# Kernel optimization log

Measured on AMD Instinct MI355X. Metric: run time of the kernel, lower is better.

Reference implementation:

```python
"""Hybrid streaming-encoder trunk: DEPTH layers, each a single sandwich-normalised mixer sub-layer
with two parallel head groups (Hymba-style) sharing one combined input projection and one output
projection:
  group A (512 ch, 8 heads x 64): short gated convolution  y_A = B * causal_conv_w3(C * h)
  group B (512 ch, 4 channel groups x 128): multi-scale trailing mean pooling (windows 2,4,8,16)
           minus identity, per-group linear map, per-channel scale
Each branch is widened Mamba-style with a SiLU gate path of its own width.

Inputs:  x (BATCH, SEQ, D_MODEL) float32 plus per-layer parameters stacked over DEPTH.
Output:  (BATCH, SEQ, D_MODEL) residual stream after DEPTH layers.
"""
import jax, jax.numpy as jnp
from jax import lax

D_MODEL = 1024
BATCH = 2
SEQ = 8192
DEPTH = 2

MIX_WIDTH = D_MODEL
CONV_WIDTH_CH = MIX_WIDTH // 2
CONV_K = 3
POOL_WIDTH_CH = MIX_WIDTH - CONV_WIDTH_CH
POOL_WINDOWS = (2, 4, 8, 16)
N_POOL_GROUPS = len(POOL_WINDOWS)
POOL_GC = POOL_WIDTH_CH // N_POOL_GROUPS
IN_COLS = 4 * CONV_WIDTH_CH + 2 * POOL_WIDTH_CH
RMS_EPS = 1e-6


def rmsnorm(x, g):
    xf = x.astype(jnp.float32)
    inv = lax.rsqrt(jnp.mean(xf * xf, axis=-1, keepdims=True) + RMS_EPS)
    return (xf * inv).astype(x.dtype) * g


def causal_depthwise_conv3(v, w, b):
    S = v.shape[1]
    vp = jnp.pad(v, ((0, 0), (CONV_K - 1, 0), (0, 0)))
    y = w[0] * vp[:, 0:S] + w[1] * vp[:, 1:S + 1] + w[2] * vp[:, 2:S + 2]
    return y + b


def multiscale_pool(u, w_pool, scale):
    Bz, S, C = u.shape
    uf = u.astype(jnp.float32)
    cs = jnp.cumsum(uf, axis=1)
    count_pos = jnp.arange(1, S + 1, dtype=jnp.float32)[None, :, None]
    outs = []
    for g, w in enumerate(POOL_WINDOWS):
        sl = slice(g * POOL_GC, (g + 1) * POOL_GC)
        csg = cs[..., sl]
        prev = jnp.pad(csg, ((0, 0), (w, 0), (0, 0)))[:, :S]
        mean = (csg - prev) / jnp.minimum(count_pos, float(w))
        outs.append(mean - uf[..., sl])
    p = jnp.concatenate(outs, axis=-1).astype(u.dtype).reshape(Bz, S, N_POOL_GROUPS, POOL_GC)
    y = jnp.einsum('bsgc,gcd->bsgd', p, w_pool).reshape(Bz, S, C)
    return y * scale


def setup_inputs(seed: int = 0) -> dict:
    key = jax.random.key(seed)
    ks = jax.random.split(key, 10)
    f32 = jnp.float32
    x = jax.random.normal(ks[0], (BATCH, SEQ, D_MODEL), f32)
    pre_norm = 1.0 + 0.05 * jax.random.normal(ks[1], (DEPTH, D_MODEL), f32)
    w_in = jax.random.normal(ks[2], (DEPTH, D_MODEL, IN_COLS), f32) * D_MODEL ** -0.5
    conv_w = jax.random.normal(ks[3], (DEPTH, CONV_K, CONV_WIDTH_CH), f32) * CONV_K ** -0.5
    conv_b = 0.02 * jax.random.normal(ks[4], (DEPTH, CONV_WIDTH_CH), f32)
    w_pool = jax.random.normal(ks[5], (DEPTH, N_POOL_GROUPS, POOL_GC, POOL_GC), f32) * POOL_GC ** -0.5
    pool_scale = 1.0 + 0.05 * jax.random.normal(ks[6], (DEPTH, POOL_WIDTH_CH), f32)
    w_out = jax.random.normal(ks[7], (DEPTH, MIX_WIDTH, D_MODEL), f32) * MIX_WIDTH ** -0.5
    post_norm = 1.0 + 0.05 * jax.random.normal(ks[8], (DEPTH, D_MODEL), f32)
    return {"x": x, "pre_norm": pre_norm, "w_in": w_in, "conv_w": conv_w, "conv_b": conv_b,
            "w_pool": w_pool, "pool_scale": pool_scale, "w_out": w_out, "post_norm": post_norm}


def reference(x, pre_norm, w_in, conv_w, conv_b, w_pool, pool_scale, w_out, post_norm):
    A = CONV_WIDTH_CH
    P = POOL_WIDTH_CH
    for l in range(DEPTH):
        hn = rmsnorm(x, pre_norm[l])
        proj = jnp.einsum('bsd,dc->bsc', hn, w_in[l])
        b_a = proj[..., 0:A]
        c_a = proj[..., A:2 * A]
        h_a = proj[..., 2 * A:3 * A]
        z_a = proj[..., 3 * A:4 * A]
        u_b = proj[..., 4 * A:4 * A + P]
        z_b = proj[..., 4 * A + P:4 * A + 2 * P]
        y_a = b_a * causal_depthwise_conv3(c_a * h_a, conv_w[l], conv_b[l])
        y_a = y_a * jax.nn.silu(z_a)
        y_b = multiscale_pool(u_b, w_pool[l], pool_scale[l]) * jax.nn.silu(z_b)
        y = jnp.concatenate([y_a, y_b], axis=-1)
        out = jnp.einsum('bsc,cd->bsd', y, w_out[l])
        x = x + rmsnorm(out, post_norm[l])
    return x
```

## Files before the change

kernel.hip:

```cpp
#include <hip/hip_runtime.h>
#include <cstdio>
#include <cstdint>
#ifndef MK_QUAD
#define MK_QUAD 1
#endif
namespace pg8 {
#define PG8_LAS __attribute__((address_space(3)))
typedef unsigned short bf16_t;
typedef short bf16x8 __attribute__((ext_vector_type(8)));
typedef float f32x4 __attribute__((ext_vector_type(4)));
typedef unsigned u32x4 __attribute__((ext_vector_type(4)));
constexpr int BM = 256, BK = 64, HALF = 128, HTB = HALF * BK * 2  , STAGE_BYTES = 8 * HTB, NXCD = 8, WGM = 8;

__host__ __device__ __forceinline__ int lds_byte(int r, int c) { const int st = (r >> 4) * 2 + (c >> 5), rr = r & 15, cc = c & 31, ob = rr * 64 + cc * 2; return st * 1024 + (ob ^ (((ob >> 9) & 1) << 5)); }
__host__ __device__ __forceinline__ void stage_rc(int b, int& R, int& C) { const int st = b / 1024, sb = b % 1024, swz = sb ^ (((sb >> 9) & 1) << 5); R = (st >> 1) * 16 + swz / 64; C = (st & 1) * 32 + (swz % 64) / 2; }
__host__ __device__ __forceinline__ int perm32(int rho) { const int n = rho >> 4, i = rho & 15; return 8 * (i >> 2) + 4 * n + (i & 3); }

struct Unit { int pm, pn; };
struct Gemm { const bf16_t* A; const bf16_t* Bt; int M, N, K; };

struct StaticOrder {
    int nM, nN, nwg, G, c;
    __host__ __device__ __forceinline__ void init(int M, int N, int G_, int c_) { nM = M / BM; nN = N / BM; nwg = nM * nN; G = G_; c = c_; }
    __host__ __device__ __forceinline__ bool next(int i, Unit& u) const {
// ... 50 lines not shown
template <int W> __device__ __forceinline__ u32x4 mixB_blockT(const f32x4 (&cu)[2], const f32x4 (&pq)[2], const f32x4 (&sg)[2], float rc, float maskf) {
    float o[8];
#pragma unroll
    for (int e = 0; e < 8; ++e) {
        const float uv = cu[e >> 2][e & 3];
        float s = uv + shl_zero<1>(uv); if (W >= 4) s += shl_zero<2>(s); if (W >= 8) s += shl_zero<4>(s); if (W >= 16) s += shl_zero<8>(s);
        s = fmaf(row_ror<W - 1>(pq[e >> 2][e & 3]), maskf, s);
        o[e] = (s * rc - uv) * sg[e >> 2][e & 3];
    }
    u32x4 wv; wv.x = cvt_pk_bf16(o[0], o[1]); wv.y = cvt_pk_bf16(o[2], o[3]); wv.z = cvt_pk_bf16(o[4], o[5]); wv.w = cvt_pk_bf16(o[6], o[7]); return wv;
}
__device__ __forceinline__ void st_sc1_f32x4(float* p, const f32x4& v) {
    __hip_atomic_store((unsigned long long*)p, ((unsigned long long)__float_as_uint(v[1]) << 32) | __float_as_uint(v[0]), __ATOMIC_RELAXED, __HIP_MEMORY_SCOPE_AGENT);
    __hip_atomic_store((unsigned long long*)p + 1, ((unsigned long long)__float_as_uint(v[3]) << 32) | __float_as_uint(v[2]), __ATOMIC_RELAXED, __HIP_MEMORY_SCOPE_AGENT);
}
__device__ __forceinline__ void st_pay_u32x2(void* p, const u32x2& v) {
    *(u32x2*)p = v;
}
__device__ __forceinline__ void st_pay_u32x4(void* p, const u32x4& v) {
    *(u32x4*)p = v;
}
__device__ __forceinline__ void st_pay_f32(float* p, float v) {
    *p = v;
}
__device__ __forceinline__ f32x4 ld_sc1_f32x4(const float* p) {
    const unsigned long long a = __hip_atomic_load((unsigned long long*)p, __ATOMIC_RELAXED, __HIP_MEMORY_SCOPE_AGENT), b = __hip_atomic_load((unsigned long long*)p + 1, __ATOMIC_RELAXED, __HIP_MEMORY_SCOPE_AGENT);
    return (f32x4){__uint_as_float((unsigned)a), __uint_as_float((unsigned)(a >> 32)), __uint_as_float((unsigned)b), __uint_as_float((unsigned)(b >> 32))};
}

struct EpiMix {
    static constexpr bool PERM = false, AFTER_DRAIN = false;
    bf16_t* Y; const float* ssqp; const float* convw; const float* convb; const float* pscale;
    float* halo; unsigned* flags; unsigned* tmo; unsigned epoch;
    __device__ __forceinline__ void wait_flag(const Unit& u, int lane) const {
        unsigned sp = 0; unsigned* fl = flags + ((u.pm - 1) * 12 + u.pn) * 16; const unsigned want = 4u;
        while ((unsigned)__builtin_amdgcn_readfirstlane(__hip_atomic_load(fl, __ATOMIC_RELAXED, __HIP_MEMORY_SCOPE_AGENT)) < want) { __builtin_amdgcn_s_sleep(1);
            if (++sp > (1u << 20)) { if (lane == 0) __hip_atomic_store(tmo, 0x500u | (unsigned)u.pn, __ATOMIC_RELAXED, __HIP_MEMORY_SCOPE_AGENT); break; } }
    }
    __device__ __forceinline__ f32x4 pre_issue(const Unit& u) const { f32x4 p = {0.f, 0.f, 0.f, 0.f}; if (threadIdx.x < 256) p = *(const f32x4*)(ssqp + (size_t)(u.pm * BM + threadIdx.x) * 4); return p; }
    __device__ __forceinline__ void pre_finish(const Unit& u, const f32x4& p, PG8_LAS unsigned char* lds) const {
        PG8_LAS float* INV = (PG8_LAS float*)(lds + EPI_INV_OFF); volatile PG8_LAS unsigned* KEY = (volatile PG8_LAS unsigned*)(lds + EPI_MISC_OFF + 64);
        if (threadIdx.x < 256) INV[threadIdx.x] = rsqrtf(((p[0] + p[1]) + (p[2] + p[3])) * (1.0f / 1024.0f) + 1e-6f);
        if (threadIdx.x == 0) KEY[0] = (epoch << 16) | (unsigned)u.pm;
        asm volatile("s_waitcnt lgkmcnt(0)" ::: "memory");
    }
    __device__ __forceinline__ u32x4 b_block(int g, const f32x4 (&cu)[2], const f32x4 (&pu)[2], const f32x4 (&sg)[2], float rc, int fr) const {
        f32x4 q[2]; u32x4 r;
        if (g == 0) { lead_sums<2>(pu, q); r = mixB_blockT<2>(cu, q, sg, rc, fr < 1 ? 1.0f : 0.0f); }
        else if (g == 1) { lead_sums<4>(pu, q); r = mixB_blockT<4>(cu, q, sg, rc, fr < 3 ? 1.0f : 0.0f); }
        else if (g == 2) { lead_sums<8>(pu, q); r = mixB_blockT<8>(cu, q, sg, rc, fr < 7 ? 1.0f : 0.0f); }
        else { lead_sums<16>(pu, q); r = mixB_blockT<16>(cu, q, sg, rc, fr < 15 ? 1.0f : 0.0f); }
        return r;
    }
    __device__ __forceinline__ void operator()(f32x4 (&acc)[2][2][4][2], const Unit& u, int wr, int wc, int fr, int fq, PG8_LAS unsigned char* lds, int wid, int lane) const {
        asm volatile("" : "+v"(fr), "+v"(fq), "+v"(lane));
        PG8_LAS float* HB = (PG8_LAS float*)(lds + EPI_HB_OFF);
        PG8_LAS float* INV = (PG8_LAS float*)(lds + EPI_INV_OFF);
        volatile PG8_LAS unsigned* KEY = (volatile PG8_LAS unsigned*)(lds + EPI_MISC_OFF + 64);
        const unsigned key = (epoch << 16) | (unsigned)u.pm;
        if (KEY[0] != key) {
            const int t = threadIdx.x;
            if (t < 256) { const f32x4 p = *(const f32x4*)(ssqp + (size_t)(u.pm * BM + t) * 4); INV[t] = rsqrtf(((p[0] + p[1]) + (p[2] + p[3])) * (1.0f / 1024.0f) + 1e-6f); }
            asm volatile("s_waitcnt lgkmcnt(0)" ::: "memory"); __builtin_amdgcn_s_barrier(); asm volatile("" ::: "memory");
            if (t == 0) KEY[0] = key;
        }
        const int rl = wr * 64 + fr, row0 = u.pm * BM + rl;
        const bool need = (u.pm & 31) != 0;
        float* halo_out = halo + (size_t)(u.pn * 64 + u.pm) * HALO_TILE;
        const float* halo_in = halo_out - HALO_TILE;
        unsigned* myflag = flags + (u.pm * 12 + u.pn) * 16;
        float inv[2][4];
#pragma unroll
        for (int ai = 0; ai < 2; ++ai)
#pragma unroll
            for (int m = 0; m < 4; ++m) inv[ai][m] = INV[rl + ai * HALF + m * 16];
        const f32x4 zero = {0.f, 0.f, 0.f, 0.f};
        if (u.pn < 8) {
            const int chl = 16 * wc + 4 * fq, chg = 64 * u.pn + chl;
            const f32x4 w0 = *(const f32x4*)(convw + chg), w1 = *(const f32x4*)(convw + 512 + chg), w2 = *(const f32x4*)(convw + 1024 + chg), cb = *(const f32x4*)(convb + chg);
            if (wr == 1 && fr >= 14) { const float s = inv[1][3]; st_sc1_f32x4(halo_out + fr * 128 + chl, (acc[1][0][3][1] * s) * (acc[1][1][3][0] * s)); }
#pragma unroll
            for (int ai = 0; ai < 2; ++ai)
#pragma unroll
                for (int m = 0; m < 4; ++m) { const float s = inv[ai][m]; const f32x4 b = acc[ai][0][m][0] * s, c = acc[ai][0][m][1] * s, h = acc[ai][1][m][0] * s, z = acc[ai][1][m][1] * s; f32x4 g;
#pragma unroll
                    for (int j = 0; j < 4; ++j) g[j] = b[j] * silu_f(z[j]);
                    acc[ai][0][m][0] = g; acc[ai][0][m][1] = c * h; }
            if (fr >= 14) {
                *(PG8_LAS f32x4*)(HB + (wr * 16 + fr) * HBS + chl) = acc[0][0][3][1];
                if (wr == 0) *(PG8_LAS f32x4*)(HB + (32 + fr) * HBS + chl) = acc[1][0][3][1];
            }
            asm volatile("s_waitcnt lgkmcnt(0)" ::: "memory"); __builtin_amdgcn_s_barrier(); asm volatile("" ::: "memory");
            if (wr == 1) { asm volatile("s_waitcnt vmcnt(0)" ::: "memory"); if (lane == 0) __hip_atomic_fetch_add(myflag, 1u, __ATOMIC_RELAXED, __HIP_MEMORY_SCOPE_AGENT); }
            u32x2 o[2][4];
            { const f32x4 pv = (fr >= 14) ? *(const PG8_LAS f32x4*)(HB + ((1 + wr) * 16 + fr) * HBS + chl) : zero;
              o[1][0] = mixA_block(acc[1][0][0][0], acc[1][0][0][1], pv, w0, w1, w2, cb); }
#pragma unroll
            for (int m = 1; m < 4; ++m) o[1][m] = mixA_block(acc[1][0][m][0], acc[1][0][m][1], acc[1][0][m - 1][1], w0, w1, w2, cb);
            f32x4 pvg = zero;
            if (wr == 1) { if (fr >= 14) pvg = *(const PG8_LAS f32x4*)(HB + fr * HBS + chl); }
            else if (need) { wait_flag(u, lane); if (fr >= 14) pvg = ld_sc1_f32x4(halo_in + fr * 128 + chl); }
#pragma unroll
            for (int m = 1; m < 4; ++m) o[0][m] = mixA_block(acc[0][0][m][0], acc[0][0][m][1], acc[0][0][m - 1][1], w0, w1, w2, cb);
            o[0][0] = mixA_block(acc[0][0][0][0], acc[0][0][0][1], pvg, w0, w1, w2, cb);
            bf16_t* yp = Y + (size_t)row0 * 1024 + chg;
#pragma unroll
            for (int ai = 0; ai < 2; ++ai)
#pragma unroll
                for (int m = 0; m < 4; ++m) st_pay_u32x2(yp + (size_t)(ai * HALF + 16 * m) * 1024, o[ai][m]);
        } else {
            const int g = u.pn - 8, dl = 32 * wc + 8 * fq;
            const f32x4 sc0 = *(const f32x4*)(pscale + 128 * g + dl), sc1 = *(const f32x4*)(pscale + 128 * g + dl + 4);
            if (wr == 1) { const float s = inv[1][3]; st_sc1_f32x4(halo_out + fr * 128 + dl, acc[1][0][3][0] * s); st_sc1_f32x4(halo_out + fr * 128 + dl + 4, acc[1][0][3][1] * s); }
#pragma unroll
            for (int ai = 0; ai < 2; ++ai)
#pragma unroll
                for (int m = 0; m < 4; ++m) { const float s = inv[ai][m];
#pragma unroll
                    for (int n = 0; n < 2; ++n) { const f32x4 uu = acc[ai][0][m][n] * s, z = acc[ai][1][m][n] * s; f32x4 sg;
#pragma unroll
                        for (int j = 0; j < 4; ++j) sg[j] = (n ? sc1[j] : sc0[j]) * silu_f(z[j]);
                        acc[ai][0][m][n] = uu; acc[ai][1][m][n] = sg; } }
#pragma unroll
            for (int n = 0; n < 2; ++n) {
                *(PG8_LAS f32x4*)(HB + (wr * 16 + fr) * HBS + dl + 4 * n) = acc[0][0][3][n];
                if (wr == 0) *(PG8_LAS f32x4*)(HB + (32 + fr) * HBS + dl + 4 * n) = acc[1][0][3][n];
            }
            asm volatile("s_waitcnt lgkmcnt(0)" ::: "memory"); __builtin_amdgcn_s_barrier(); asm volatile("" ::: "memory");
            if (wr == 1) { asm volatile("s_waitcnt vmcnt(0)" ::: "memory"); if (lane == 0) __hip_atomic_fetch_add(myflag, 1u, __ATOMIC_RELAXED, __HIP_MEMORY_SCOPE_AGENT); }
            const int tpos0 = (u.pm * BM + rl) & 8191;
            const float fw = (float)(2 << g);
#define MIXB_RC(ai, m) (need ? (1.0f / fw) : 1.0f / fminf((float)(tpos0 + (ai) * HALF + (m) * 16 + 1), fw))
            u32x4 o[2][4];
            { f32x4 pv[2]; pv[0] = *(const PG8_LAS f32x4*)(HB + ((1 + wr) * 16 + fr) * HBS + dl); pv[1] = *(const PG8_LAS f32x4*)(HB + ((1 + wr) * 16 + fr) * HBS + dl + 4);
              o[1][0] = b_block(g, acc[1][0][0], pv, acc[1][1][0], MIXB_RC(1, 0), fr); }
#pragma unroll
            for (int m = 1; m < 4; ++m) o[1][m] = b_block(g, acc[1][0][m], acc[1][0][m - 1], acc[1][1][m], MIXB_RC(1, m), fr);
            f32x4 pvg[2]; pvg[0] = zero; pvg[1] = zero;
            if (wr == 1) { pvg[0] = *(const PG8_LAS f32x4*)(HB + fr * HBS + dl); pvg[1] = *(const PG8_LAS f32x4*)(HB + fr * HBS + dl + 4); }
            else if (need) { wait_flag(u, lane); pvg[0] = ld_sc1_f32x4(halo_in + fr * 128 + dl); pvg[1] = ld_sc1_f32x4(halo_in + fr * 128 + dl + 4); }
#pragma unroll
            for (int m = 1; m < 4; ++m) o[0][m] = b_block(g, acc[0][0][m], acc[0][0][m - 1], acc[0][1][m], MIXB_RC(0, m), fr);
            o[0][0] = b_block(g, acc[0][0][0], pvg, acc[0][1][0], MIXB_RC(0, 0), fr);
#undef MIXB_RC
            bf16_t* yp = Y + (size_t)row0 * 1024 + 512 + 128 * g + dl;
#pragma unroll
            for (int ai = 0; ai < 2; ++ai)
#pragma unroll
                for (int m = 0; m < 4; ++m) st_pay_u32x4(yp + (size_t)(ai * HALF + 16 * m) * 1024, o[ai][m]);
        }
    }
};

template <int MODE> struct EpiRms {
    static constexpr bool PERM = true, AFTER_DRAIN = true;
    const bf16_t* base_b; float* out_f; bf16_t* out_b; float* ssq_out; const float* gpost;
    unsigned long long* xslot; unsigned* tmo; unsigned tag;
    __device__ __forceinline__ int pre_issue(const Unit&) const { return 0; }
    __device__ __forceinline__ void pre_finish(const Unit&, int, PG8_LAS unsigned char*) const {}
    __device__ __forceinline__ void fused(f32x4 (&acc)[2][2][4][2], const Unit& u, int wr, int wc, int fr, int fq, PG8_LAS unsigned char* lds, int wid, int lane) const {
        PG8_LAS float* P = (PG8_LAS float*)lds;
        PG8_LAS float* S = (PG8_LAS float*)(lds + 4096);
#pragma unroll
        for (int ai = 0; ai < 2; ++ai)
#pragma unroll
            for (int m = 0; m < 4; ++m) { float s = 0.f;
#pragma unroll
                for (int bj = 0; bj < 2; ++bj)
#pragma unroll
                    for (int n = 0; n < 2; ++n) { const f32x4 x = acc[ai][bj][m][n]; s += (x[0] * x[0] + x[1] * x[1]) + (x[2] * x[2] + x[3] * x[3]); }
                s += __shfl_xor(s, 16); s += __shfl_xor(s, 32);
                if (fq == 0) P[(ai * HALF + wr * 64 + m * 16 + fr) * 4 + wc] = s; }
        asm volatile("s_waitcnt lgkmcnt(0)" ::: "memory"); __builtin_amdgcn_s_barrier(); asm volatile("" ::: "memory");
        const int row = wid * 32 + (lane & 31);
        unsigned long long* slot = xslot + (size_t)(u.pm * BM + row) * 4;
        if (lane < 32) { const f32x4 p = *(const PG8_LAS f32x4*)(P + row * 4); const float t = (p[0] + p[1]) + (p[2] + p[3]);
            __hip_atomic_store(slot + u.pn, ((unsigned long long)tag << 32) | __float_as_uint(t), __ATOMIC_RELAXED, __HIP_MEMORY_SCOPE_AGENT); }
        const int col0 = u.pn * BM + wc * 32 + 8 * fq;
        const size_t off0 = (size_t)(u.pm * BM + wr * 64 + fr) * 1024 + col0;
        u32x4 rb[2][4][2];
#define RMS_LOAD_RES(ai) do { _Pragma("unroll") for (int m = 0; m < 4; ++m) _Pragma("unroll") for (int bj = 0; bj < 2; ++bj) \
            rb[ai][m][bj] = *(const u32x4*)(base_b + off0 + (size_t)((ai) * HALF + m * 16) * 1024 + bj * HALF); } while (0)
        RMS_LOAD_RES(0);
        f32x4 gv[2][2];
#pragma unroll
        for (int bj = 0; bj < 2; ++bj)
#pragma unroll
            for (int n = 0; n < 2; ++n) gv[bj][n] = *(const f32x4*)(gpost + col0 + bj * HALF + 4 * n);
        if (lane < 32) { float t = 0.f; unsigned sp = 0;
            for (;;) { bool ok = true; t = 0.f;
#pragma unroll
                for (int k = 0; k < 4; ++k) { const unsigned long long g = __hip_atomic_load(slot + k, __ATOMIC_RELAXED, __HIP_MEMORY_SCOPE_AGENT); ok &= ((unsigned)(g >> 32) == tag); t += __uint_as_float((unsigned)g); }
// ... 34 lines not shown
    for (int i = 0; i < 2; ++i) { int R, C; stage_rc(tid * 16 + i * 8192, R, C); const int Rb = Epi::PERM ? ((R & ~31) + perm32(R & 31)) : R;
        voffA[i] = (unsigned)(R * K + C) * 2u; voffB[i] = (unsigned)(Rb * K + C) * 2u; }
    const size_t kstep = (size_t)(BK * 2);
    const size_t hstep = (size_t)HALF * K * 2;
    const size_t tstep = 2 * hstep;
    const unsigned ldsw = (unsigned)wid * 1024u;
    const int aoff = lds_byte(wr * 64 + fr, fq * 8), boff = lds_byte(wc * 32 + fr, fq * 8);
#define PG8_SA(b, h) (((b) * 2 + (h)) * HTB)
#define PG8_SB(b, h) ((4 + (b) * 2 + (h)) * HTB)
#define PG8_STAGE(bufoff, gbase, voff) do { _Pragma("unroll") for (int _i = 0; _i < 2; ++_i) \
        __builtin_amdgcn_global_load_lds((const unsigned*)((const char*)(gbase) + (voff)[_i]), (PG8_LAS unsigned*)(lds + (bufoff) + ldsw + _i * 8192), 16, 0, 0); } while (0)
#define PG8_LDA(dst, b, h) do { _Pragma("unroll") for (int m = 0; m < 4; ++m) _Pragma("unroll") for (int k = 0; k < 2; ++k) dst[m][k] = *(const PG8_LAS bf16x8*)(lds + PG8_SA(b, h) + aoff + m * 2048 + k * 1024); } while (0)
#define PG8_LDB(dst, b, h) do { _Pragma("unroll") for (int n = 0; n < 2; ++n) _Pragma("unroll") for (int k = 0; k < 2; ++k) dst[n][k] = *(const PG8_LAS bf16x8*)(lds + PG8_SB(b, h) + boff + n * 2048 + k * 1024); } while (0)
#define PG8_MMA(ai, bj, At, Bt) do { __builtin_amdgcn_s_setprio(1); _Pragma("unroll") for (int m = 0; m < 4; ++m) _Pragma("unroll") for (int n = 0; n < 2; ++n) _Pragma("unroll") for (int k = 0; k < 2; ++k) \
        acc[ai][bj][m][n] = __builtin_amdgcn_mfma_f32_16x16x32_bf16(Bt[n][k], At[m][k], acc[ai][bj][m][n], 0, 0, 0); __builtin_amdgcn_s_setprio(0); } while (0)
#define PG8_WAIT_V(n) asm volatile("s_waitcnt vmcnt(" #n ")" ::: "memory")
#define PG8_WAIT_L(n) asm volatile("s_waitcnt lgkmcnt(" #n ")" ::: "memory")
#define PG8_BAR __builtin_amdgcn_s_barrier()
#define PG8_SCHED __builtin_amdgcn_sched_barrier(0)
    Unit cur, nxt; int ui = 0;
    if (!S.next(0, cur)) return;
    f32x4 acc[2][2][4][2];
#pragma unroll
    for (int a = 0; a < 2; ++a)
#pragma unroll
        for (int b = 0; b < 2; ++b)
#pragma unroll
            for (int m = 0; m < 4; ++m)
#pragma unroll
                for (int n = 0; n < 2; ++n) acc[a][b][m][n] = (f32x4){0.f, 0.f, 0.f, 0.f};
    bf16x8 At[4][2], B0[2][2], B1[2][2];
    const char* cA = (const char*)g.A + (size_t)cur.pm * tstep; const char* cB = (const char*)g.Bt + (size_t)cur.pn * tstep;
    S.a_ready(cur);
    const auto pre = E.pre_issue(cur);
    if constexpr (SP2) {
        PG8_STAGE(PG8_SB(0, 0), cB, voffB); PG8_STAGE(PG8_SB(0, 1), cB + hstep, voffB); PG8_STAGE(PG8_SA(0, 0), cA, voffA); PG8_STAGE(PG8_SA(0, 1), cA + hstep, voffA);
        E.pre_finish(cur, pre, lds);
        if (wr == 1) PG8_BAR;
        PG8_WAIT_V(2); PG8_BAR;
        PG8_STAGE(PG8_SB(1, 0), cB + kstep, voffB); PG8_STAGE(PG8_SA(1, 0), cA + kstep, voffA); PG8_STAGE(PG8_SB(1, 1), cB + hstep + kstep, voffB);
        PG8_WAIT_V(6); PG8_BAR;
    } else {
        PG8_STAGE(PG8_SB(0, 0), cB, voffB); PG8_STAGE(PG8_SA(0, 0), cA, voffA); PG8_STAGE(PG8_SB(0, 1), cB + hstep, voffB); PG8_STAGE(PG8_SA(0, 1), cA + hstep, voffA);
        if (wr == 1) PG8_BAR;
        PG8_WAIT_V(4); PG8_BAR;
        PG8_STAGE(PG8_SB(1, 0), cB + kstep, voffB); PG8_STAGE(PG8_SA(1, 0), cA + kstep, voffA); PG8_STAGE(PG8_SB(1, 1), cB + hstep + kstep, voffB);
        PG8_WAIT_V(6); PG8_BAR;
    }
    for (;;) {
        const bool has_next = S.next(ui + 1, nxt);
        const char* nA = has_next ? (const char*)g.A + (size_t)nxt.pm * tstep : cA; const char* nB = has_next ? (const char*)g.Bt + (size_t)nxt.pn * tstep : cB;
        for (int t = 0; t < nt; t += 2) {
            const bool last = (t == nt - 2);
            const char* a1 = cA + (size_t)(t + 1) * kstep;
            const char* a2 = last ? nA : cA + (size_t)(t + 2) * kstep; const char* b2 = last ? nB : cB + (size_t)(t + 2) * kstep;
            const char* a3 = a2 + kstep; const char* b3 = b2 + kstep;
            if (last && has_next) S.a_ready(nxt);
            if constexpr (SP2) {
            PG8_LDB(B0, 0, 0); PG8_LDB(B1, 0, 1); PG8_SCHED; PG8_LDA(At, 0, 0); PG8_STAGE(PG8_SA(1, 1), a1 + hstep, voffA);
            PG8_WAIT_V(8); PG8_WAIT_L(0); PG8_BAR; PG8_MMA(0, 0, At, B0); PG8_MMA(0, 1, At, B1); PG8_BAR; PG8_SCHED;
            PG8_LDA(At, 0, 1); PG8_STAGE(PG8_SB(0, 0), b2, voffB); PG8_STAGE(PG8_SB(0, 1), b2 + hstep, voffB); PG8_STAGE(PG8_SA(0, 0), a2, voffA);
            PG8_WAIT_V(8); PG8_WAIT_L(0); PG8_BAR; PG8_MMA(1, 0, At, B0); PG8_MMA(1, 1, At, B1); PG8_BAR; PG8_SCHED;
            PG8_LDB(B0, 1, 0); PG8_LDB(B1, 1, 1); PG8_SCHED; PG8_LDA(At, 1, 0); PG8_STAGE(PG8_SA(0, 1), a2 + hstep, voffA);
            PG8_WAIT_V(8); PG8_WAIT_L(0); PG8_BAR; PG8_MMA(0, 0, At, B0); PG8_MMA(0, 1, At, B1); PG8_BAR; PG8_SCHED;
            PG8_LDA(At, 1, 1); PG8_STAGE(PG8_SB(1, 0), b3, voffB); PG8_STAGE(PG8_SB(1, 1), b3 + hstep, voffB); PG8_STAGE(PG8_SA(1, 0), a3, voffA);
            PG8_WAIT_V(8); PG8_WAIT_L(0); PG8_BAR; PG8_MMA(1, 0, At, B0); PG8_MMA(1, 1, At, B1); PG8_BAR; PG8_SCHED;
            } else {
            PG8_LDB(B0, 0, 0); PG8_SCHED; PG8_LDA(At, 0, 0); PG8_STAGE(PG8_SA(1, 1), a1 + hstep, voffA);
            PG8_WAIT_L(8); PG8_BAR; PG8_WAIT_L(0); PG8_MMA(0, 0, At, B0); PG8_BAR; PG8_SCHED;
            PG8_LDB(B1, 0, 1); PG8_STAGE(PG8_SB(0, 0), b2, voffB);
// ... 30 lines not shown
    if constexpr (!ALIGN_EPI) { if (wr == 0) PG8_BAR; }
    PG8_BAR;
    if constexpr (Epi::AFTER_DRAIN) { E.fused(acc, cur, wr, wc, fr, fq, lds, wid, lane); S.done(cur); }
#undef PG8_SA
#undef PG8_SB
#undef PG8_STAGE
#undef PG8_LDA
#undef PG8_LDB
#undef PG8_MMA
#undef PG8_WAIT_V
#undef PG8_WAIT_L
#undef PG8_BAR
#undef PG8_SCHED
}
}

constexpr int NWAVES = 8;
#ifndef MK_N_LAUNCHES
#define MK_N_LAUNCHES 1
#endif
constexpr int N_LAUNCHES = MK_N_LAUNCHES;
constexpr int N_PHASES = 5;

constexpr int D = 1024, BATCH = 2, SEQ = 8192, DEPTH = 2, M = BATCH * SEQ, NIN = 3072;
constexpr size_t MiB = 1u << 20;
constexpr size_t WS_CTL = 0, CTL_ZERO_BYTES = 192 * 1024;
constexpr size_t WS_W1T = 2 * MiB;
constexpr size_t WS_W2T = 14 * MiB;
constexpr size_t WS_SSQ = 18 * MiB;
constexpr size_t WS_XSLOT = 19 * MiB;
constexpr size_t WS_HALO = 20 * MiB;
constexpr size_t WS_XB = 32 * MiB;
constexpr size_t WS_Y = 64 * MiB;
constexpr size_t WS_END = 96 * MiB;
constexpr int CW_TMO = 0, CW_BAR = 4096, CW_CNT = 8192, CW_XCC = 12288, CW_FLAG = 16384;
static_assert((CW_FLAG + 2 * 768 * 16) * 4 <= (int)CTL_ZERO_BYTES, "ctl words inside the memset region");

constexpr int RING_BYTES = 131072;
constexpr int HB_OFF = RING_BYTES;
constexpr int MISC_OFF = pg8::EPI_MISC_OFF;
constexpr int LDS_BYTES = pg8::EPI_LDS_END;
constexpr int SCR_STRIDE = 17408;
static_assert(pg8::HB_BYTES <= 25600 && 8 * SCR_STRIDE <= MISC_OFF && LDS_BYTES <= 160 * 1024, "LDS map");

#define GAS __attribute__((address_space(1)))
#define LAS __attribute__((address_space(3)))
typedef unsigned short bf16;
typedef unsigned v4u __attribute__((ext_vector_type(4)));
typedef unsigned v2u __attribute__((ext_vector_type(2)));
typedef float f32x4 __attribute__((ext_vector_type(4)));
typedef float f32x16 __attribute__((ext_vector_type(16)));
#define LDS_WAIT() asm volatile("s_waitcnt lgkmcnt(0)" ::: "memory")
#define VM_WAIT() asm volatile("s_waitcnt vmcnt(0)" ::: "memory")
__device__ __forceinline__ unsigned f2bf(float f) { unsigned u = __builtin_bit_cast(unsigned, f); return (u + 0x7fffu + ((u >> 16) & 1u)) >> 16; }
__device__ __forceinline__ unsigned pk2(float lo, float hi) { return f2bf(lo) | (f2bf(hi) << 16); }

#define XB_TMO      128
#define XB_XCNT(j)  (256  + 64 * (j))
#define XB_XSUB(j)  (1280 + 64 * (j))
#define XB_XGEN(j)  (2304 + 64 * (j))
#define XB_TOP      3328
#define XB_TOPGEN   3392
#define XCD_BAR_WORDS 3456
#define XB_SPIN_CAP (1u << 18)

__device__ __forceinline__ unsigned xb_ld(unsigned* p)              { return __hip_atomic_load(p, __ATOMIC_RELAXED, __HIP_MEMORY_SCOPE_AGENT); }
__device__ __forceinline__ unsigned xb_add(unsigned* p, unsigned v) { return __hip_atomic_fetch_add(p, v, __ATOMIC_RELAXED, __HIP_MEMORY_SCOPE_AGENT); }
// ... 100 lines not shown
        v4u o; o.x = pk2(s[0 * 33] * g0[0], s[1 * 33] * g0[1]); o.y = pk2(s[2 * 33] * g0[2], s[3 * 33] * g0[3]); o.z = pk2(s[4 * 33] * g1[0], s[5 * 33] * g1[1]); o.w = pk2(s[6 * 33] * g1[2], s[7 * 33] * g1[3]);
        *(v4u*)(d.WT + (size_t)(d.n0 + n) * D + d.k0 + 8 * c) = o; }
    LDS_WAIT(); asm volatile("" ::: "memory");
}
__device__ __forceinline__ void p0_pool_item(const float* win, const float* gpre, const float* wpool, bf16* W1T, LAS float* scr, int item, int lane) {
    const int db = item & 3, g = (item >> 2) & 3, kb = item >> 4;
    const int k0 = 32 * kb, d0 = 32 * db, i = lane & 31, h = lane >> 5;
    float b[64];
#pragma unroll
    for (int s = 0; s < 64; ++s) b[s] = wpool[(size_t)(g * 128 + 2 * s + h) * 128 + d0 + i];
#pragma unroll
    for (int r = 0; r < 16; ++r) { const int kk = 2 * r + h; const f32x4 v = *(const f32x4*)(win + (size_t)(k0 + kk) * NIN + 2048 + 128 * g + 4 * i); const float gs = gpre[k0 + kk];
        LAS float* d = scr + kk * 129 + 4 * i; d[0] = v[0] * gs; d[1] = v[1] * gs; d[2] = v[2] * gs; d[3] = v[3] * gs; }
    LDS_WAIT(); asm volatile("" ::: "memory");
    f32x16 acc;
#pragma unroll
    for (int r = 0; r < 16; ++r) acc[r] = 0.f;
#pragma unroll
    for (int s = 0; s < 64; ++s) { const float a = scr[i * 129 + 2 * s + h]; acc = __builtin_amdgcn_mfma_f32_32x32x2f32(a, b[s], acc, 0, 0, 0); }
    const int d = d0 + i, n = 256 * (8 + g) + 32 * (d >> 5) + 16 * ((d >> 2) & 1) + 4 * ((d >> 3) & 3) + (d & 3);
#pragma unroll
    for (int q = 0; q < 4; ++q) { v2u o; o.x = pk2(acc[4 * q + 0], acc[4 * q + 1]); o.y = pk2(acc[4 * q + 2], acc[4 * q + 3]); *(v2u*)(W1T + (size_t)n * D + k0 + 8 * q + 4 * h) = o; }
    LDS_WAIT(); asm volatile("" ::: "memory");
}

struct Args { const float* in[9]; float* out; unsigned char* ws; int ph_lo, ph_hi; };

__device__ __forceinline__ void p0_prologue(const Args& a, LAS unsigned char* lds, int gw, int NGW, int wave, int lane) {
    LAS float* scr = (LAS float*)(lds + wave * SCR_STRIDE);
    const float* x = a.in[0]; const float* pre_norm = a.in[1]; const float* w_in = a.in[2]; const float* w_pool = a.in[5]; const float* w_out = a.in[7];
    bf16* W1T = (bf16*)(a.ws + WS_W1T); bf16* W2T = (bf16*)(a.ws + WS_W2T); bf16* XB = (bf16*)(a.ws + WS_XB); float* SSQ = (float*)(a.ws + WS_SSQ);
    constexpr int I_POOL = DEPTH * 512, I_W1 = DEPTH * 80 * 16, I_W2 = DEPTH * 32 * 16, I_TR = I_W1 + I_W2;
    { unsigned long long* xs = (unsigned long long*)(a.ws + WS_XSLOT);
      for (int i = gw * 64 + lane; i < DEPTH * M * 4; i += NGW * 64) xs[i] = 0ull; }
#define P0_TR_DESC(d, r_) do { int r = (r_); \
        if (r < I_W1) { const int l = r / 1280, q = r % 1280, nbi = q % 80, kb = q / 80;     \
            const int n0 = nbi < 64 ? 32 * nbi : 256 * (8 + ((nbi - 64) >> 2)) + 128 + 32 * ((nbi - 64) & 3); \
            d.W = w_in + (size_t)l * D * NIN; d.gs = pre_norm + l * D; d.WT = W1T + (size_t)l * NIN * D; d.ldw = NIN; d.n0 = n0; d.srccol = w1_srccol(n0 + (lane & 31)); d.k0 = 64 * kb; } \
        else { r -= I_W1; const int l = r >> 9, q = r & 511, nb = q & 31, kb = q >> 5; \
            d.W = w_out + (size_t)l * D * D; d.gs = nullptr; d.WT = W2T + (size_t)l * D * D; d.ldw = D; d.n0 = 32 * nb; d.srccol = 32 * nb + (lane & 31); d.k0 = 64 * kb; } } while (0)
    if (NGW == 2048) {
        if (gw < I_POOL) {
            TrItem d; float v[32]; const bool has = gw < I_TR - 3 * 1024;
            if (has) { P0_TR_DESC(d, 3 * 1024 + gw); tr_load(d, lane, v); }
            { const int l = gw >> 9; p0_pool_item(w_in + (size_t)l * D * NIN, pre_norm + l * D, w_pool + (size_t)l * 4 * 128 * 128, W1T + (size_t)l * NIN * D, scr, gw & 511, lane); }
            if (has) tr_finish(d, v, scr, lane);
        } else {
            TrItem d0, d1, d2; float v0[32], v1[32], v2[32]; const int t0 = (gw - 1024) * 3;
            P0_TR_DESC(d0, t0); tr_load(d0, lane, v0); P0_TR_DESC(d1, t0 + 1); tr_load(d1, lane, v1); P0_TR_DESC(d2, t0 + 2); tr_load(d2, lane, v2);
            tr_finish(d0, v0, scr, lane); tr_finish(d1, v1, scr, lane); tr_finish(d2, v2, scr, lane);
        }
    } else {
        for (int it = gw; it < I_POOL + I_TR; it += NGW) {
            if (it < I_POOL) { const int l = it >> 9; p0_pool_item(w_in + (size_t)l * D * NIN, pre_norm + l * D, w_pool + (size_t)l * 4 * 128 * 128, W1T + (size_t)l * NIN * D, scr, it & 511, lane); }
            else { TrItem d; float v[32]; P0_TR_DESC(d, it - I_POOL); tr_load(d, lane, v); tr_finish(d, v, scr, lane); }
        }
    }
#undef P0_TR_DESC
    for (int r0 = gw; r0 < M; r0 += 4 * NGW) {
        f32x4 v[4][4];
#pragma unroll
        for (int q = 0; q < 4; ++q) { const f32x4* xr = (const f32x4*)(x + (size_t)(r0 + q * NGW) * D) + lane;
#pragma unroll
            for (int j = 0; j < 4; ++j) v[q][j] = (r0 + q * NGW < M) ? __builtin_nontemporal_load(xr + 64 * j) : (f32x4){0.f, 0.f, 0.f, 0.f}; }
#pragma unroll
        for (int q = 0; q < 4; ++q) { const int r = r0 + q * NGW; if (r >= M) break; float s = 0.f;
#pragma unroll
// ... 6 lines not shown
    }
}

__global__ void __launch_bounds__(NWAVES * 64, 2) mk_fwd(Args args) {
    extern __shared__ __attribute__((aligned(16))) unsigned char lds_raw[];
    LAS unsigned char* lds = (LAS unsigned char*)lds_raw;
    volatile LAS unsigned* MISC = (volatile LAS unsigned*)(lds + MISC_OFF);
    const int tid = threadIdx.x, lane = tid & 63, wave = __builtin_amdgcn_readfirstlane(tid >> 6);
    const int G = gridDim.x;
    unsigned char* ws = args.ws;
    unsigned* ctl = (unsigned*)(ws + WS_CTL);
    if (tid < 64) MISC[tid] = 0u;
    __syncthreads();
    if (tid == 0) __hip_atomic_store(ctl + CW_XCC + blockIdx.x, xb_xcc_id() + 1u, __ATOMIC_RELAXED, __HIP_MEMORY_SCOPE_AGENT);
    XcdBarrier bar; bar.bar = ctl + CW_BAR; bar.x = 0; bar.st = nullptr;
    if (N_LAUNCHES == 1) bar = xcd_barrier_post(ctl + CW_BAR, MISC + 8);
#define GRID_BAR() do { if (N_LAUNCHES == 1) xcd_barrier(bar); } while (0)
    const int lo = args.ph_lo, hi = args.ph_hi;
#define IN(k) (lo <= (k) && (k) < hi)
    bf16* W1T = (bf16*)(ws + WS_W1T); bf16* W2T = (bf16*)(ws + WS_W2T); bf16* XB = (bf16*)(ws + WS_XB); bf16* Y = (bf16*)(ws + WS_Y);
    float* SSQ = (float*)(ws + WS_SSQ);

#define PHASE_P0() do { if (IN(0)) { p0_prologue(args, lds, blockIdx.x * NWAVES + wave, G * NWAVES, wave, lane); GRID_BAR(); } } while (0)
    int my_pm; { pg8::StaticOrder S; S.init(M, NIN, G, (int)blockIdx.x); pg8::Unit u0, u1; S.next(0, u0); my_pm = u0.pm; bool same = true; for (int i = 1; S.next(i, u1); ++i) same &= (u1.pm == u0.pm);
                 pg8::StaticOrder S2; S2.init(M, D, G, (int)blockIdx.x); S2.next(0, u1); same &= (u1.pm == u0.pm) && G == 256; if (!same) my_pm = -1; }
    const bool quad = (MK_QUAD != 0) && N_LAUNCHES == 1 && my_pm >= 0;
    unsigned* seamw = ctl + CW_CNT + (my_pm < 0 ? 0 : my_pm) * 16;
#define SEAM_DONE(s_) do { if (quad) seam_arrive(seamw + (s_) * 1024, MISC[17] != 0u); else GRID_BAR(); } while (0)
#define SEAM_WAIT(s_) do { if (quad) seam_wait(seamw + (s_) * 1024, 4u, ctl + CW_TMO, 0x600u + (s_)); } while (0)
#define PHASE_G1(l) do { if (IN(1 + 2 * (l))) { \
            if ((l) > 0) SEAM_WAIT(1); \
            pg8::Gemm g{XB, W1T + (size_t)(l) * NIN * D, M, NIN, D}; pg8::StaticOrder S; S.init(M, NIN, G, (int)blockIdx.x); \
            pg8::EpiMix E{Y, SSQ, args.in[3] + (size_t)(l) * 3 * 512, args.in[4] + (size_t)(l) * 512, args.in[6] + (size_t)(l) * 512, \
                          (float*)(ws + WS_HALO) + (size_t)(l) * 768 * pg8::HALO_TILE, ctl + CW_FLAG + (l) * 768 * 16, ctl + CW_TMO, (unsigned)((l) + 1)}; \
            pg8::gemm_phase<pg8::EpiMix, pg8::StaticOrder, true, true>(lds, g, S, E); \
            SEAM_DONE(2 * (l)); } } while (0)
#define PHASE_G2_0() do { if (IN(2)) { \
        SEAM_WAIT(0); \
        pg8::Gemm g{Y, W2T, M, D, D}; pg8::StaticOrder S; S.init(M, D, G, (int)blockIdx.x); \
        pg8::EpiRms<0> E{XB, nullptr, XB, SSQ, args.in[8], (unsigned long long*)(ws + WS_XSLOT), ctl + CW_TMO, 1u}; \
        pg8::gemm_phase<pg8::EpiRms<0>, pg8::StaticOrder, false, true>(lds, g, S, E); SEAM_DONE(1); } } while (0)
#define PHASE_G2_1(last) do { if (IN(4)) { \
        SEAM_WAIT(2); \
        pg8::Gemm g{Y, W2T + (size_t)D * D, M, D, D}; pg8::StaticOrder S; S.init(M, D, G, (int)blockIdx.x); \
        pg8::EpiRms<1> E{XB, args.out, nullptr, nullptr, args.in[8] + D, (unsigned long long*)(ws + WS_XSLOT) + (size_t)M * 4, ctl + CW_TMO, 2u}; \
        pg8::gemm_phase<pg8::EpiRms<1>, pg8::StaticOrder, false, true>(lds, g, S, E); if (!(last)) GRID_BAR(); } } while (0)
    PHASE_P0();
    if (quad && tid == 0) {
        const unsigned c0 = (blockIdx.x & 7u) + 8u * ((blockIdx.x >> 3) & 7u); const unsigned mine = __hip_atomic_load(ctl + CW_XCC + blockIdx.x, __ATOMIC_RELAXED, __HIP_MEMORY_SCOPE_AGENT); unsigned diff = 0u;
        for (unsigned k = 0; k < 4; ++k) diff |= (__hip_atomic_load(ctl + CW_XCC + c0 + 64u * k, __ATOMIC_RELAXED, __HIP_MEMORY_SCOPE_AGENT) != mine) ? 1u : 0u;
        MISC[17] = diff;
    }
    __syncthreads();
    PHASE_G1(0);
    PHASE_G2_0();
    PHASE_G1(1);
    PHASE_G2_1(true);
#undef PHASE_P0
#undef SEAM_DONE
#undef SEAM_WAIT
#undef PHASE_G2_0
#undef PHASE_G2_1
#undef PHASE_G1
#undef IN
#undef GRID_BAR
}

// ... 23 lines not shown
```

Before: 311.8 us.

## Replace halo flag handshake with epoch-tagged 64-bit halo words in conv epilogue

The conv-branch halo exchange between adjacent row tiles now stores each halo value as a 64-bit word carrying the layer epoch in its high half. The consumer spins on those words directly instead of waiting for a separate counter flag and then reloading the halo. This removes the producer's vmcnt drain and flag atomic, plus the dependent load round trip on the consumer side. The change also drops the early INV prefetch (pre_issue/pre_finish) from the GEMM prologue and adds a zero-initialised workspace region for the tagged halo. The cost is doubled halo storage and wider per-lane polling loads.

```diff
diff --git a/kernel.hip b/kernel.hip
--- a/kernel.hip
+++ b/kernel.hip
@@ -106,17 +106,20 @@
     static constexpr bool PERM = false, AFTER_DRAIN = false;
     bf16_t* Y; const float* ssqp; const float* convw; const float* convb; const float* pscale;
     float* halo; unsigned* flags; unsigned* tmo; unsigned epoch;
+    unsigned long long* hga;
+    __device__ __forceinline__ void sweepA(const unsigned long long* g, bool active, f32x4& v, const Unit& u, int lane) const {
+        for (unsigned sp = 0;;) { bool ok = true;
+            if (active) {
+#pragma unroll
+                for (int k = 0; k < 4; ++k) { const unsigned long long x = __hip_atomic_load((unsigned long long*)g + k, __ATOMIC_RELAXED, __HIP_MEMORY_SCOPE_AGENT); v[k] = __uint_as_float((unsigned)x); ok &= ((unsigned)(x >> 32) == epoch); } }
+            if (__all(ok)) return;
+            __builtin_amdgcn_s_sleep(2);
+            if (++sp > (1u << 20)) { if (lane == 0) __hip_atomic_store(tmo, 0x500u | (unsigned)u.pn, __ATOMIC_RELAXED, __HIP_MEMORY_SCOPE_AGENT); return; } }
+    }
     __device__ __forceinline__ void wait_flag(const Unit& u, int lane) const {
         unsigned sp = 0; unsigned* fl = flags + ((u.pm - 1) * 12 + u.pn) * 16; const unsigned want = 4u;
         while ((unsigned)__builtin_amdgcn_readfirstlane(__hip_atomic_load(fl, __ATOMIC_RELAXED, __HIP_MEMORY_SCOPE_AGENT)) < want) { __builtin_amdgcn_s_sleep(1);
             if (++sp > (1u << 20)) { if (lane == 0) __hip_atomic_store(tmo, 0x500u | (unsigned)u.pn, __ATOMIC_RELAXED, __HIP_MEMORY_SCOPE_AGENT); break; } }
-    }
-    __device__ __forceinline__ f32x4 pre_issue(const Unit& u) const { f32x4 p = {0.f, 0.f, 0.f, 0.f}; if (threadIdx.x < 256) p = *(const f32x4*)(ssqp + (size_t)(u.pm * BM + threadIdx.x) * 4); return p; }
-    __device__ __forceinline__ void pre_finish(const Unit& u, const f32x4& p, PG8_LAS unsigned char* lds) const {
-        PG8_LAS float* INV = (PG8_LAS float*)(lds + EPI_INV_OFF); volatile PG8_LAS unsigned* KEY = (volatile PG8_LAS unsigned*)(lds + EPI_MISC_OFF + 64);
-        if (threadIdx.x < 256) INV[threadIdx.x] = rsqrtf(((p[0] + p[1]) + (p[2] + p[3])) * (1.0f / 1024.0f) + 1e-6f);
-        if (threadIdx.x == 0) KEY[0] = (epoch << 16) | (unsigned)u.pm;
-        asm volatile("s_waitcnt lgkmcnt(0)" ::: "memory");
     }
     __device__ __forceinline__ u32x4 b_block(int g, const f32x4 (&cu)[2], const f32x4 (&pu)[2], const f32x4 (&sg)[2], float rc, int fr) const {
         f32x4 q[2]; u32x4 r;
@@ -152,7 +155,10 @@
         if (u.pn < 8) {
             const int chl = 16 * wc + 4 * fq, chg = 64 * u.pn + chl;
             const f32x4 w0 = *(const f32x4*)(convw + chg), w1 = *(const f32x4*)(convw + 512 + chg), w2 = *(const f32x4*)(convw + 1024 + chg), cb = *(const f32x4*)(convb + chg);
-            if (wr == 1 && fr >= 14) { const float s = inv[1][3]; st_sc1_f32x4(halo_out + fr * 128 + chl, (acc[1][0][3][1] * s) * (acc[1][1][3][0] * s)); }
+            unsigned long long* ga = hga + (size_t)(u.pn * 64 + u.pm) * 128 + (fr >= 14 ? (fr - 14) * 64 + chl : 0);
+            if (wr == 1 && fr >= 14) { const float s = inv[1][3]; const f32x4 t = (acc[1][0][3][1] * s) * (acc[1][1][3][0] * s);
+#pragma unroll
+                for (int j = 0; j < 4; ++j) __hip_atomic_store(ga + j, ((unsigned long long)epoch << 32) | __float_as_uint(t[j]), __ATOMIC_RELAXED, __HIP_MEMORY_SCOPE_AGENT); }
 #pragma unroll
             for (int ai = 0; ai < 2; ++ai)
 #pragma unroll
@@ -165,7 +171,6 @@
                 if (wr == 0) *(PG8_LAS f32x4*)(HB + (32 + fr) * HBS + chl) = acc[1][0][3][1];
             }
             asm volatile("s_waitcnt lgkmcnt(0)" ::: "memory"); __builtin_amdgcn_s_barrier(); asm volatile("" ::: "memory");
-            if (wr == 1) { asm volatile("s_waitcnt vmcnt(0)" ::: "memory"); if (lane == 0) __hip_atomic_fetch_add(myflag, 1u, __ATOMIC_RELAXED, __HIP_MEMORY_SCOPE_AGENT); }
             u32x2 o[2][4];
             { const f32x4 pv = (fr >= 14) ? *(const PG8_LAS f32x4*)(HB + ((1 + wr) * 16 + fr) * HBS + chl) : zero;
               o[1][0] = mixA_block(acc[1][0][0][0], acc[1][0][0][1], pv, w0, w1, w2, cb); }
@@ -173,7 +178,7 @@
             for (int m = 1; m < 4; ++m) o[1][m] = mixA_block(acc[1][0][m][0], acc[1][0][m][1], acc[1][0][m - 1][1], w0, w1, w2, cb);
             f32x4 pvg = zero;
             if (wr == 1) { if (fr >= 14) pvg = *(const PG8_LAS f32x4*)(HB + fr * HBS + chl); }
-            else if (need) { wait_flag(u, lane); if (fr >= 14) pvg = ld_sc1_f32x4(halo_in + fr * 128 + chl); }
+            else if (need) sweepA(ga - 128, fr >= 14, pvg, u, lane);
 #pragma unroll
             for (int m = 1; m < 4; ++m) o[0][m] = mixA_block(acc[0][0][m][0], acc[0][0][m][1], acc[0][0][m - 1][1], w0, w1, w2, cb);
             o[0][0] = mixA_block(acc[0][0][0][0], acc[0][0][0][1], pvg, w0, w1, w2, cb);
@@ -230,8 +235,6 @@
     static constexpr bool PERM = true, AFTER_DRAIN = true;
     const bf16_t* base_b; float* out_f; bf16_t* out_b; float* ssq_out; const float* gpost;
     unsigned long long* xslot; unsigned* tmo; unsigned tag;
-    __device__ __forceinline__ int pre_issue(const Unit&) const { return 0; }
-    __device__ __forceinline__ void pre_finish(const Unit&, int, PG8_LAS unsigned char*) const {}
     __device__ __forceinline__ void fused(f32x4 (&acc)[2][2][4][2], const Unit& u, int wr, int wc, int fr, int fq, PG8_LAS unsigned char* lds, int wid, int lane) const {
         PG8_LAS float* P = (PG8_LAS float*)lds;
         PG8_LAS float* S = (PG8_LAS float*)(lds + 4096);
@@ -332,10 +335,8 @@
     bf16x8 At[4][2], B0[2][2], B1[2][2];
     const char* cA = (const char*)g.A + (size_t)cur.pm * tstep; const char* cB = (const char*)g.Bt + (size_t)cur.pn * tstep;
     S.a_ready(cur);
-    const auto pre = E.pre_issue(cur);
     if constexpr (SP2) {
         PG8_STAGE(PG8_SB(0, 0), cB, voffB); PG8_STAGE(PG8_SB(0, 1), cB + hstep, voffB); PG8_STAGE(PG8_SA(0, 0), cA, voffA); PG8_STAGE(PG8_SA(0, 1), cA + hstep, voffA);
-        E.pre_finish(cur, pre, lds);
         if (wr == 1) PG8_BAR;
         PG8_WAIT_V(2); PG8_BAR;
         PG8_STAGE(PG8_SB(1, 0), cB + kstep, voffB); PG8_STAGE(PG8_SA(1, 0), cA + kstep, voffA); PG8_STAGE(PG8_SB(1, 1), cB + hstep + kstep, voffB);
@@ -432,7 +433,8 @@
 constexpr size_t WS_HALO = 20 * MiB;
 constexpr size_t WS_XB = 32 * MiB;
 constexpr size_t WS_Y = 64 * MiB;
-constexpr size_t WS_END = 96 * MiB;
+constexpr size_t WS_HGA = 96 * MiB;
+constexpr size_t WS_END = 97 * MiB;
 constexpr int CW_TMO = 0, CW_BAR = 4096, CW_CNT = 8192, CW_XCC = 12288, CW_FLAG = 16384;
 static_assert((CW_FLAG + 2 * 768 * 16) * 4 <= (int)CTL_ZERO_BYTES, "ctl words inside the memset region");
 
@@ -599,7 +601,9 @@
     bf16* W1T = (bf16*)(a.ws + WS_W1T); bf16* W2T = (bf16*)(a.ws + WS_W2T); bf16* XB = (bf16*)(a.ws + WS_XB); float* SSQ = (float*)(a.ws + WS_SSQ);
     constexpr int I_POOL = DEPTH * 512, I_W1 = DEPTH * 80 * 16, I_W2 = DEPTH * 32 * 16, I_TR = I_W1 + I_W2;
     { unsigned long long* xs = (unsigned long long*)(a.ws + WS_XSLOT);
-      for (int i = gw * 64 + lane; i < DEPTH * M * 4; i += NGW * 64) xs[i] = 0ull; }
+      for (int i = gw * 64 + lane; i < DEPTH * M * 4; i += NGW * 64) xs[i] = 0ull;
+      unsigned long long* hz = (unsigned long long*)(a.ws + WS_HGA);
+      for (int i = gw * 64 + lane; i < DEPTH * 8 * 64 * 128; i += NGW * 64) hz[i] = 0ull; }
 #define P0_TR_DESC(d, r_) do { int r = (r_); \
         if (r < I_W1) { const int l = r / 1280, q = r % 1280, nbi = q % 80, kb = q / 80;     \
             const int n0 = nbi < 64 ? 32 * nbi : 256 * (8 + ((nbi - 64) >> 2)) + 128 + 32 * ((nbi - 64) & 3); \
@@ -672,7 +676,7 @@
             if ((l) > 0) SEAM_WAIT(1); \
             pg8::Gemm g{XB, W1T + (size_t)(l) * NIN * D, M, NIN, D}; pg8::StaticOrder S; S.init(M, NIN, G, (int)blockIdx.x); \
             pg8::EpiMix E{Y, SSQ, args.in[3] + (size_t)(l) * 3 * 512, args.in[4] + (size_t)(l) * 512, args.in[6] + (size_t)(l) * 512, \
-                          (float*)(ws + WS_HALO) + (size_t)(l) * 768 * pg8::HALO_TILE, ctl + CW_FLAG + (l) * 768 * 16, ctl + CW_TMO, (unsigned)((l) + 1)}; \
+                          (float*)(ws + WS_HALO) + (size_t)(l) * 768 * pg8::HALO_TILE, ctl + CW_FLAG + (l) * 768 * 16, ctl + CW_TMO, (unsigned)((l) + 1), (unsigned long long*)(ws + WS_HGA) + (size_t)(l) * 8 * 64 * 128}; \
             pg8::gemm_phase<pg8::EpiMix, pg8::StaticOrder, true, true>(lds, g, S, E); \
             SEAM_DONE(2 * (l)); } } while (0)
 #define PHASE_G2_0() do { if (IN(2)) { \
```

New measurement: 305.5 us. 2.0% less time.
